# Kernel optimization log

Hardware: AMD Instinct MI355X
Metric: run time of the kernel (lower is better)

Reference implementation:

```python
"""Hybrid streaming encoder trunk: one inference step for two request groups sharing one set of weights.

Frames are grouped into chunks of CHUNK = 64 positions; every mixer is chunk-causal.
Layer pattern (DEPTH = 4): even layers = short gated conv (A) || GLA (B) as parallel head groups
behind one combined input projection and one output projection; odd layers = chunk-band softmax
attention with relative-position bias and QK-norm (C). Every layer ends with a dense SwiGLU FFN.
Pre-RMSNorm before every sub-layer.

Inputs:
  x_prompt   (BATCH, SEQ, D_MODEL)            first SEQ frames of BATCH new streams (positions 0..SEQ-1)
  x_sample   (DEC_BATCH, DEC_SEQ, D_MODEL)    next frames of running streams (positions PAST_LEN..)
  state_conv (N_EVEN, DEC_BATCH, 2, CONV_DIM) last 2 conv-input rows of mixer A per even layer
  state_gla  (N_EVEN, DEC_BATCH, GLA_HEADS, GLA_HEAD_K, GLA_HEAD_V) GLA matrix state per even layer
  cache_k / cache_v (N_ODD, DEC_BATCH, min(8*CHUNK, PAST_LEN), ATT_HEADS, ATT_HEAD_DIM)
             newest K (QK-normed) / V rows of mixer C per odd layer
  followed by the weights.
Output tuple:
  (y_prompt (BATCH, SEQ, D_MODEL),
   y_sample (DEC_BATCH, DEC_SEQ, D_MODEL),
   conv_prompt (N_EVEN, BATCH, 2, CONV_DIM), gla_prompt (N_EVEN, BATCH, GLA_HEADS, GLA_HEAD_K, GLA_HEAD_V),
   k_prompt, v_prompt (N_ODD, BATCH, min(8*CHUNK, SEQ), ATT_HEADS, ATT_HEAD_DIM),
   conv_sample (N_EVEN, DEC_BATCH, 2, CONV_DIM), gla_sample (N_EVEN, DEC_BATCH, GLA_HEADS, GLA_HEAD_K, GLA_HEAD_V),
   k_sample, v_sample (N_ODD, DEC_BATCH, min(8*CHUNK, PAST_LEN), ATT_HEADS, ATT_HEAD_DIM))
"""
import jax, jax.numpy as jnp
from jax import lax
import numpy as np

D_MODEL = 1024
BATCH = 4
SEQ = 4096
DEPTH = 4
DEC_BATCH = 8
DEC_SEQ = 64
PAST_LEN = 4096

CHUNK = 64
N_EVEN = (DEPTH + 1) // 2
N_ODD = DEPTH // 2
EPS = 1e-6
NEG_INF = -1e30
CONV_DIM = D_MODEL // 2
CONV_WIDTH = 3
GLA_HEADS = 4
GLA_DV = D_MODEL // 2
GLA_DK = GLA_DV // 2
GLA_HEAD_V = GLA_DV // GLA_HEADS
GLA_HEAD_K = GLA_DK // GLA_HEADS
GATE_RANK = 16
GATE_NORM = 16.0
MIX_AB = CONV_DIM + GLA_DV
IN_SIZES = (CONV_DIM, CONV_DIM, CONV_DIM, GLA_DK, GLA_DK, GLA_DV, GLA_DV, GATE_RANK)
IN_AB = sum(IN_SIZES)
ATT_HEADS = 16
ATT_HEAD_DIM = 64
ATT_DIM = ATT_HEADS * ATT_HEAD_DIM
N_PREV_CHUNKS = 8
BAND_ROWS = N_PREV_CHUNKS * CHUNK
MAX_REL = 256
REL_SIZE = MAX_REL + CHUNK
D_FF = ((8 * D_MODEL // 3 + 255) // 256) * 256


def rms_norm(x, g):
    xf = x.astype(jnp.float32)
    y = xf * lax.rsqrt(jnp.mean(xf * xf, axis=-1, keepdims=True) + EPS)
    return (y * g.astype(jnp.float32)).astype(x.dtype)


def short_conv_mixer(c_gate, b_gate, h, conv_w, prev):
    T = h.shape[1]
    u = c_gate * h
    up = jnp.concatenate([prev.astype(u.dtype), u], axis=1)
    y = sum(conv_w[i] * up[:, i:i + T] for i in range(CONV_WIDTH))
    return b_gate * y, up[:, T:]


def gla_scan(q, k, v, log_a, s0):
    B, T, H, DK = q.shape
    DV = v.shape[-1]
    L = min(T, CHUNK)
    n = T // L

    def blocks(a):
        return a.reshape(B, n, L, H, a.shape[-1]).swapaxes(0, 1)

    causal = jnp.tril(jnp.ones((L, L), dtype=bool))

    def step(S, blk):
        qc, kc, vc, gc = blk
        b = jnp.cumsum(gc, axis=1)
        b_last = b[:, -1]
        q_e = qc * jnp.exp(b)
        k_e = kc * jnp.exp(-b)
        att = jnp.where(causal, jnp.einsum('bihd,bjhd->bhij', q_e, k_e), 0.0)
        o = jnp.einsum('bhij,bjhv->bihv', att, vc) + jnp.einsum('bihd,bhdv->bihv', q_e, S)
        k_dec = kc * jnp.exp(b_last[:, None] - b)
        S = jnp.exp(b_last)[..., None] * S + jnp.einsum('bjhd,bjhv->bhdv', k_dec, vc)
        return S, o

    S, o = lax.scan(step, s0.astype(jnp.float32), (blocks(q), blocks(k), blocks(v), blocks(log_a)))
    return o.swapaxes(0, 1).reshape(B, T, H, DV), S


def gla_mixer(q, k, v, g, gk_low, gk_w2, gk_b, onorm, s0):
    B, T, _ = q.shape
    f32 = jnp.float32
    shp_k = (B, T, GLA_HEADS, GLA_HEAD_K)
    shp_v = (B, T, GLA_HEADS, GLA_HEAD_V)
    qh = q.astype(f32).reshape(shp_k) * GLA_HEAD_K ** -0.5
    kh = k.astype(f32).reshape(shp_k)
    vh = v.astype(f32).reshape(shp_v)
    log_a = jax.nn.log_sigmoid((gk_low @ gk_w2 + gk_b).astype(f32)).reshape(shp_k) / GATE_NORM
    o, s_new = gla_scan(qh, kh, vh, log_a, s0)
    o = rms_norm(o, onorm) * jax.nn.silu(g.astype(f32)).reshape(shp_v)
    return o.reshape(B, T, GLA_DV).astype(q.dtype), s_new


def band_attention(q, k, v, k_hist, v_hist, pos0, rel_bias):
    B, T, H, Dh = q.shape
    W = k_hist.shape[1]
    L = min(T, CHUNK)
    n = T // L
    k_all = jnp.concatenate([k_hist.astype(k.dtype), k], axis=1)
    v_all = jnp.concatenate([v_hist.astype(v.dtype), v], axis=1)
    scale = Dh ** -0.5

    def one_block(c):
        start = c * L
        qc = lax.dynamic_slice_in_dim(q, start, L, axis=1)
        kc = lax.dynamic_slice_in_dim(k_all, start, W + L, axis=1)
        vc = lax.dynamic_slice_in_dim(v_all, start, W + L, axis=1)
        q_pos = pos0 + start + jnp.arange(L)
        k_pos = pos0 - W + start + jnp.arange(W + L)
        q_chunk = q_pos[:, None] // CHUNK
        k_chunk = k_pos[None, :] // CHUNK
        allowed = (k_pos[None, :] >= 0) & (k_chunk <= q_chunk) & (k_chunk >= q_chunk - N_PREV_CHUNKS)
        rel = jnp.clip(q_pos[:, None] - k_pos[None, :], -(CHUNK - 1), MAX_REL) + (CHUNK - 1)
        bias = rel_bias[:, rel].astype(jnp.float32)
        s = jnp.einsum('bqhd,bkhd->bhqk', qc, kc).astype(jnp.float32) * scale + bias
        p = jax.nn.softmax(jnp.where(allowed, s, NEG_INF), axis=-1).astype(vc.dtype)
        return jnp.einsum('bhqk,bkhd->bqhd', p, vc)

    out = lax.map(one_block, jnp.arange(n))
    return out.swapaxes(0, 1).reshape(B, T, H, Dh)


def swiglu_ffn(h, w_in, w_out):
    gate, up = jnp.split(h @ w_in, 2, axis=-1)
    return (jax.nn.silu(gate) * up) @ w_out


def trunk(x, pos0, keep_rows, conv_prev, gla_prev, k_hist, v_hist,
          norm_mix, norm_ffn, w_in_ab, conv_w, gla_gk_w2, gla_gk_b, gla_onorm, w_out_ab,
          w_qkv, q_norm, k_norm, rel_bias, w_o_att, w_ffn_in, w_ffn_out):
    B, T, _ = x.shape
    split_at = [int(s) for s in np.cumsum(IN_SIZES)[:-1]]
    conv_new, gla_new, k_new, v_new = [], [], [], []
    for layer in range(DEPTH):
        h = rms_norm(x, norm_mix[layer])
        if layer % 2 == 0:
            e = layer // 2
            c_g, b_g, hc, q, k, v, g, gk_low = jnp.split(h @ w_in_ab[e], split_at, axis=-1)
            ya, cs = short_conv_mixer(c_g, b_g, hc, conv_w[e], conv_prev[e])
            yb, ss = gla_mixer(q, k, v, g, gk_low, gla_gk_w2[e], gla_gk_b[e], gla_onorm[e], gla_prev[e])
            x = x + jnp.concatenate([ya, yb], axis=-1) @ w_out_ab[e]
            conv_new.append(cs)
            gla_new.append(ss)
        else:
            o = layer // 2
            qkv = (h @ w_qkv[o]).reshape(B, T, 3, ATT_HEADS, ATT_HEAD_DIM)
            q = rms_norm(qkv[:, :, 0], q_norm[o])
            k = rms_norm(qkv[:, :, 1], k_norm[o])
            v = qkv[:, :, 2]
            att = band_attention(q, k, v, k_hist[o], v_hist[o], pos0, rel_bias[o])
            x = x + att.reshape(B, T, ATT_DIM) @ w_o_att[o]
            k_new.append(jnp.concatenate([k_hist[o].astype(k.dtype), k], axis=1)[:, -keep_rows:])
            v_new.append(jnp.concatenate([v_hist[o].astype(v.dtype), v], axis=1)[:, -keep_rows:])
        x = x + swiglu_ffn(rms_norm(x, norm_ffn[layer]), w_ffn_in[layer], w_ffn_out[layer])
    return x, jnp.stack(conv_new), jnp.stack(gla_new), jnp.stack(k_new), jnp.stack(v_new)


def setup_inputs(seed: int = 0) -> dict:
    key = jax.random.key(seed)
    ks = jax.random.split(key, 24)

    def nrm(k, shape, scale):
        return jax.random.normal(k, shape, jnp.float32) * scale

    win_rows = min(BAND_ROWS, PAST_LEN)
    return {
        "x_prompt": nrm(ks[0], (BATCH, SEQ, D_MODEL), 1.0),
        "x_sample": nrm(ks[1], (DEC_BATCH, DEC_SEQ, D_MODEL), 1.0),
        "state_conv": nrm(ks[2], (N_EVEN, DEC_BATCH, CONV_WIDTH - 1, CONV_DIM), 1.0),
        "state_gla": nrm(ks[3], (N_EVEN, DEC_BATCH, GLA_HEADS, GLA_HEAD_K, GLA_HEAD_V), 0.5),
        "cache_k": nrm(ks[4], (N_ODD, DEC_BATCH, win_rows, ATT_HEADS, ATT_HEAD_DIM), 1.0),
        "cache_v": nrm(ks[5], (N_ODD, DEC_BATCH, win_rows, ATT_HEADS, ATT_HEAD_DIM), 1.0),
        "norm_mix": 1.0 + nrm(ks[6], (DEPTH, D_MODEL), 0.02),
        "norm_ffn": 1.0 + nrm(ks[7], (DEPTH, D_MODEL), 0.02),
        "w_in_ab": nrm(ks[8], (N_EVEN, D_MODEL, IN_AB), D_MODEL ** -0.5),
        "conv_w": nrm(ks[9], (N_EVEN, CONV_WIDTH, CONV_DIM), CONV_WIDTH ** -0.5),
        "gla_gk_w2": nrm(ks[10], (N_EVEN, GATE_RANK, GLA_DK), GATE_RANK ** -0.5),
        "gla_gk_b": nrm(ks[11], (N_EVEN, GLA_DK), 0.1),
        "gla_onorm": 1.0 + nrm(ks[12], (N_EVEN, GLA_HEAD_V), 0.02),
        "w_out_ab": nrm(ks[13], (N_EVEN, MIX_AB, D_MODEL), MIX_AB ** -0.5),
        "w_qkv": nrm(ks[14], (N_ODD, D_MODEL, 3 * ATT_DIM), D_MODEL ** -0.5),
        "q_norm": 1.0 + nrm(ks[15], (N_ODD, ATT_HEAD_DIM), 0.02),
        "k_norm": 1.0 + nrm(ks[16], (N_ODD, ATT_HEAD_DIM), 0.02),
        "rel_bias": nrm(ks[17], (N_ODD, ATT_HEADS, REL_SIZE), 0.1),
        "w_o_att": nrm(ks[18], (N_ODD, ATT_DIM, D_MODEL), ATT_DIM ** -0.5),
        "w_ffn_in": nrm(ks[19], (DEPTH, D_MODEL, 2 * D_FF), D_MODEL ** -0.5),
        "w_ffn_out": nrm(ks[20], (DEPTH, D_FF, D_MODEL), D_FF ** -0.5),
    }


def reference(x_prompt, x_sample, state_conv, state_gla, cache_k, cache_v,
              norm_mix, norm_ffn, w_in_ab, conv_w, gla_gk_w2, gla_gk_b, gla_onorm, w_out_ab,
              w_qkv, q_norm, k_norm, rel_bias, w_o_att, w_ffn_in, w_ffn_out):
    B, T, _ = x_prompt.shape
    dt = x_prompt.dtype
    conv0 = jnp.zeros((N_EVEN, B, CONV_WIDTH - 1, CONV_DIM), dt)
    gla0 = jnp.zeros((N_EVEN, B, GLA_HEADS, GLA_HEAD_K, GLA_HEAD_V), jnp.float32)
    kv0 = jnp.zeros((N_ODD, B, BAND_ROWS, ATT_HEADS, ATT_HEAD_DIM), dt)
    y_prompt, conv_p, gla_p, k_p, v_p = trunk(
        x_prompt, 0, min(BAND_ROWS, T), conv0, gla0, kv0, kv0,
        norm_mix, norm_ffn, w_in_ab, conv_w, gla_gk_w2, gla_gk_b, gla_onorm, w_out_ab,
        w_qkv, q_norm, k_norm, rel_bias, w_o_att, w_ffn_in, w_ffn_out)
    y_sample, conv_s, gla_s, k_s, v_s = trunk(
        x_sample, PAST_LEN, cache_k.shape[2], state_conv, state_gla, cache_k, cache_v,
        norm_mix, norm_ffn, w_in_ab, conv_w, gla_gk_w2, gla_gk_b, gla_onorm, w_out_ab,
        w_qkv, q_norm, k_norm, rel_bias, w_o_att, w_ffn_in, w_ffn_out)
    return (y_prompt, y_sample, conv_p, gla_p, k_p, v_p, conv_s, gla_s, k_s, v_s)
```

## Files before the change

### kernel.hip

```cpp
#include <hip/hip_runtime.h>
#include <hip/hip_cooperative_groups.h>
#include <cstdio>
#include <cstdint>
namespace cg = cooperative_groups;
namespace pg8 {
#define PG8_LAS __attribute__((address_space(3)))
typedef unsigned short bf16_t;
typedef short bf16x8 __attribute__((ext_vector_type(8)));
typedef float f32x4 __attribute__((ext_vector_type(4)));
typedef unsigned u32x4 __attribute__((ext_vector_type(4)));
constexpr int BM = 256, BK = 64, HALF = 128, HTB = HALF * BK * 2  , STAGE_BYTES = 8 * HTB, NXCD = 8, WGM = 8;

__host__ __device__ __forceinline__ int lds_byte(int r, int c) { const int st = (r >> 4) * 2 + (c >> 5), rr = r & 15, cc = c & 31, ob = rr * 64 + cc * 2; return st * 1024 + (ob ^ (((ob >> 9) & 1) << 5)); }
__host__ __device__ __forceinline__ void stage_rc(int b, int& R, int& C) { const int st = b / 1024, sb = b % 1024, swz = sb ^ (((sb >> 9) & 1) << 5); R = (st >> 1) * 16 + swz / 64; C = (st & 1) * 32 + (swz % 64) / 2; }
__host__ __device__ __forceinline__ int perm32(int rho) { const int n = rho >> 4, i = rho & 15; return 8 * (i >> 2) + 4 * n + (i & 3); }

struct Unit { int pm, pn; };
struct Gemm { const bf16_t* A; const bf16_t* Bt; int M, N, K; };

struct StaticOrder {
    int nM, nN, nwg, G, c;
    __host__ __device__ void init(int M, int N, int G_, int c_) { nM = M / BM; nN = N / BM; nwg = nM * nN; G = G_; c = c_; }
    __host__ __device__ bool next(int i, Unit& u) const {
        const long L = (long)i * G + c; if (L >= nwg) return false;
        int wgid = (int)L; { const int q = nwg / NXCD, r = nwg % NXCD, xcd = wgid % NXCD, off = wgid / NXCD; wgid = (xcd < r ? xcd * (q + 1) : r * (q + 1) + (xcd - r) * q) + off; }
        const int nig = WGM * nN, gid = wgid / nig, fm = gid * WGM, gsz = (nM - fm) < WGM ? (nM - fm) : WGM;
        u.pm = fm + ((wgid % nig) % gsz); u.pn = (wgid % nig) / gsz; return true;
    }
    __device__ __forceinline__ void a_ready(const Unit&) const {}
    __device__ __forceinline__ void done(const Unit&) const {}
};
__device__ __forceinline__ unsigned cvt_pk_bf16(float lo, float hi) { unsigned r; asm volatile("v_cvt_pk_bf16_f32 %0, %1, %2" : "=v"(r) : "v"(lo), "v"(hi)); return r; }
typedef float f32x2 __attribute__((ext_vector_type(2)));
__device__ __forceinline__ float rinv_of(const float* ssq, int row) { const f32x4* q = (const f32x4*)(ssq + (size_t)row * 16); const f32x4 a = q[0], b = q[1], c = q[2], d = q[3];
    const f32x4 s = (a + b) + (c + d); return rsqrtf(((s[0] + s[1]) + (s[2] + s[3])) * (1.0f / 1024.0f) + 1e-6f); }
__device__ __forceinline__ u32x4 pack8(const f32x4& a, const f32x4& b) { u32x4 w; w.x = cvt_pk_bf16(a[0], a[1]); w.y = cvt_pk_bf16(a[2], a[3]); w.z = cvt_pk_bf16(b[0], b[1]); w.w = cvt_pk_bf16(b[2], b[3]); return w; }

struct EpiRowScale {
    static constexpr bool PERM = true, AFTER_DRAIN = false;
    bf16_t* O; int ldc; const float* ssq;
    __device__ __forceinline__ void operator()(const f32x4 (&acc)[2][2][4][2], const Unit& u, int wr, int wc, int fr, int fq) const {
        const int row0 = u.pm * BM + wr * 64 + fr, col0 = u.pn * BM + wc * 32 + 8 * fq;
#pragma unroll
        for (int ai = 0; ai < 2; ++ai)
#pragma unroll
            for (int m = 0; m < 4; ++m) { const int row = row0 + ai * HALF + m * 16; const float ri = rinv_of(ssq, row); bf16_t* rowp = O + (size_t)row * ldc + col0;
#pragma unroll
                for (int bj = 0; bj < 2; ++bj) { const f32x4 v0 = acc[ai][bj][m][0] * ri, v1 = acc[ai][bj][m][1] * ri; *(u32x4*)(rowp + bj * HALF) = pack8(v0, v1); } }
    }
};

struct EpiQKV {
    static constexpr bool PERM = true, AFTER_DRAIN = false;
    bf16_t* O; const float* ssq; const float* qn; const float* kn; float* kp; float* vp; float* ks; float* vs;
    __device__ __forceinline__ void operator()(const f32x4 (&acc)[2][2][4][2], const Unit& u, int wr, int wc, int fr, int fq) const {
        const int t = u.pn >> 2;
        const int row0 = u.pm * BM + wr * 64 + fr, lcol0 = u.pn * BM + wc * 64 + 8 * fq;
        const float* wsrc = (t == 0 ? qn : kn) + 8 * fq;
#pragma unroll
        for (int ai = 0; ai < 2; ++ai)
#pragma unroll
            for (int m = 0; m < 4; ++m) { const int row = row0 + ai * HALF + m * 16; const float ri = rinv_of(ssq, row);
                f32x4 v[2][2]; float ss = 0.f;
#pragma unroll
                for (int bj = 0; bj < 2; ++bj)
#pragma unroll
                    for (int n = 0; n < 2; ++n) { v[bj][n] = acc[ai][bj][m][n] * ri; const f32x4 x = v[bj][n]; ss += (x[0] * x[0] + x[1] * x[1]) + (x[2] * x[2] + x[3] * x[3]); }
                if (t < 2) { ss += __shfl_xor(ss, 16); ss += __shfl_xor(ss, 32); const float r2 = rsqrtf(ss * (1.0f / 64.0f) + 1e-6f);
#pragma unroll
                    for (int bj = 0; bj < 2; ++bj)
#pragma unroll
                        for (int n = 0; n < 2; ++n) v[bj][n] = v[bj][n] * r2 * *(const f32x4*)(wsrc + 32 * bj + 4 * n); }
                bf16_t* rowp = O + (size_t)row * 3072 + lcol0;
#pragma unroll
                for (int bj = 0; bj < 2; ++bj) *(u32x4*)(rowp + 32 * bj) = pack8(v[bj][0], v[bj][1]);
                if (t >= 1) { float* dst = nullptr;
                    if (row < 16384) { const int b = row >> 12, tt = row & 4095; if (tt >= 3584) dst = (t == 1 ? kp : vp) + ((size_t)(b * 512 + tt - 3584) * 1024); }
                    else { const int rs = row - 16384, b = rs >> 6, tt = rs & 63; dst = (t == 1 ? ks : vs) + ((size_t)(b * 512 + 448 + tt) * 1024); }
                    if (dst) { dst += (lcol0 & 1023);
#pragma unroll
                        for (int bj = 0; bj < 2; ++bj) { *(f32x4*)(dst + 32 * bj) = v[bj][0]; *(f32x4*)(dst + 32 * bj + 4) = v[bj][1]; } } }
            }
    }
};

struct EpiResid {
    static constexpr bool PERM = false, AFTER_DRAIN = false;
    float* X; bf16_t* XB; float* ssq_next;
    __device__ __forceinline__ void operator()(const f32x4 (&acc)[2][2][4][2], const Unit& u, int wr, int wc, int fr, int fq) const {
        typedef unsigned u32x2 __attribute__((ext_vector_type(2)));
        const int row0 = u.pm * BM + wr * 64 + fr, col0 = u.pn * BM + wc * 32 + 4 * fq;
#pragma unroll
        for (int ai = 0; ai < 2; ++ai)
#pragma unroll
            for (int m = 0; m < 4; ++m) { const int row = row0 + ai * HALF + m * 16; float* xr = X + (size_t)row * 1024 + col0; bf16_t* br = XB + (size_t)row * 1024 + col0; float ss = 0.f;
#pragma unroll
                for (int bj = 0; bj < 2; ++bj)
#pragma unroll
                    for (int n = 0; n < 2; ++n) { const f32x4 x = *(const f32x4*)(xr + bj * HALF + n * 16) + acc[ai][bj][m][n]; *(f32x4*)(xr + bj * HALF + n * 16) = x;
                        ss += (x[0] * x[0] + x[1] * x[1]) + (x[2] * x[2] + x[3] * x[3]); u32x2 w; w.x = cvt_pk_bf16(x[0], x[1]); w.y = cvt_pk_bf16(x[2], x[3]); *(u32x2*)(br + bj * HALF + n * 16) = w; }
                ss += __shfl_xor(ss, 16); ss += __shfl_xor(ss, 32);
                if (fq == 0) ssq_next[(size_t)row * 16 + u.pn * 4 + wc] = ss;
                asm volatile("" ::: "memory"); }
    }
};

struct EpiSwiGLU {
    static constexpr bool PERM = true, AFTER_DRAIN = false;
    bf16_t* H; const float* ssq;
    __device__ __forceinline__ void operator()(const f32x4 (&acc)[2][2][4][2], const Unit& u, int wr, int wc, int fr, int fq) const {
        const int row0 = u.pm * BM + wr * 64 + fr, col0 = u.pn * HALF + wc * 32 + 8 * fq;
#pragma unroll
        for (int ai = 0; ai < 2; ++ai)
#pragma unroll
            for (int m = 0; m < 4; ++m) { const int row = row0 + ai * HALF + m * 16; const float ri = rinv_of(ssq, row); f32x4 h[2];
#pragma unroll
                for (int n = 0; n < 2; ++n) { const f32x4 g = acc[ai][0][m][n] * ri, up = acc[ai][1][m][n] * ri;
#pragma unroll
                    for (int j = 0; j < 4; ++j) h[n][j] = g[j] * __builtin_amdgcn_rcpf(1.0f + __expf(-g[j])) * up[j]; }
                *(u32x4*)(H + (size_t)row * 2816 + col0) = pack8(h[0], h[1]); }
    }
};

template <class Epi, class Sched, bool ALIGN_EPI = false, bool SP2 = false>
__device__ __forceinline__ void gemm_phase(PG8_LAS unsigned char* lds, const Gemm g, const Sched& S, const Epi& E) {
    int tid_; asm volatile("v_mbcnt_lo_u32_b32 %0, -1, 0\n\tv_mbcnt_hi_u32_b32 %0, -1, %0" : "=v"(tid_)); tid_ += __builtin_amdgcn_readfirstlane(threadIdx.x >> 6) * 64;
    const int tid = tid_, wid = __builtin_amdgcn_readfirstlane(tid >> 6), lane = tid & 63, wr = wid >> 2, wc = wid & 3, fr = lane & 15, fq = lane >> 4;
    const int K = g.K, nt = K / BK;
    unsigned voffA[2], voffB[2];
#pragma unroll
    for (int i = 0; i < 2; ++i) { int R, C; stage_rc(tid * 16 + i * 8192, R, C); const int Rb = Epi::PERM ? ((R & ~31) + perm32(R & 31)) : R;
        voffA[i] = (unsigned)(R * K + C) * 2u; voffB[i] = (unsigned)(Rb * K + C) * 2u; }
    const size_t kstep = (size_t)(BK * 2);
    const size_t hstep = (size_t)HALF * K * 2;
    const size_t tstep = 2 * hstep;
    const unsigned ldsw = (unsigned)wid * 1024u;
    const int aoff = lds_byte(wr * 64 + fr, fq * 8), boff = lds_byte(wc * 32 + fr, fq * 8);
#define PG8_SA(b, h) (((b) * 2 + (h)) * HTB)
#define PG8_SB(b, h) ((4 + (b) * 2 + (h)) * HTB)
#define PG8_STAGE(bufoff, gbase, voff) do { _Pragma("unroll") for (int _i = 0; _i < 2; ++_i) \
        __builtin_amdgcn_global_load_lds((const unsigned*)((const char*)(gbase) + (voff)[_i]), (PG8_LAS unsigned*)(lds + (bufoff) + ldsw + _i * 8192), 16, 0, 0); } while (0)
#define PG8_LDA(dst, b, h) do { _Pragma("unroll") for (int m = 0; m < 4; ++m) _Pragma("unroll") for (int k = 0; k < 2; ++k) dst[m][k] = *(const PG8_LAS bf16x8*)(lds + PG8_SA(b, h) + aoff + m * 2048 + k * 1024); } while (0)
#define PG8_LDB(dst, b, h) do { _Pragma("unroll") for (int n = 0; n < 2; ++n) _Pragma("unroll") for (int k = 0; k < 2; ++k) dst[n][k] = *(const PG8_LAS bf16x8*)(lds + PG8_SB(b, h) + boff + n * 2048 + k * 1024); } while (0)
#define PG8_MMA(ai, bj, At, Bt) do { __builtin_amdgcn_s_setprio(1); _Pragma("unroll") for (int m = 0; m < 4; ++m) _Pragma("unroll") for (int n = 0; n < 2; ++n) _Pragma("unroll") for (int k = 0; k < 2; ++k) \
        acc[ai][bj][m][n] = __builtin_amdgcn_mfma_f32_16x16x32_bf16(Bt[n][k], At[m][k], acc[ai][bj][m][n], 0, 0, 0); __builtin_amdgcn_s_setprio(0); } while (0)
#define PG8_WAIT_V(n) asm volatile("s_waitcnt vmcnt(" #n ")" ::: "memory")
#define PG8_WAIT_L(n) asm volatile("s_waitcnt lgkmcnt(" #n ")" ::: "memory")
#define PG8_BAR __builtin_amdgcn_s_barrier()
#define PG8_SCHED __builtin_amdgcn_sched_barrier(0)
    Unit cur, nxt; int ui = 0;
    if (!S.next(0, cur)) return;
    f32x4 acc[2][2][4][2];
#pragma unroll
    for (int a = 0; a < 2; ++a)
#pragma unroll
        for (int b = 0; b < 2; ++b)
#pragma unroll
            for (int m = 0; m < 4; ++m)
#pragma unroll
                for (int n = 0; n < 2; ++n) acc[a][b][m][n] = (f32x4){0.f, 0.f, 0.f, 0.f};
    bf16x8 At[4][2], B0[2][2], B1[2][2];
    const char* cA = (const char*)g.A + (size_t)cur.pm * tstep; const char* cB = (const char*)g.Bt + (size_t)cur.pn * tstep;
    S.a_ready(cur);
    if constexpr (SP2) {
        PG8_STAGE(PG8_SB(0, 0), cB, voffB); PG8_STAGE(PG8_SB(0, 1), cB + hstep, voffB); PG8_STAGE(PG8_SA(0, 0), cA, voffA); PG8_STAGE(PG8_SA(0, 1), cA + hstep, voffA);
        if (wr == 1) PG8_BAR;
        PG8_WAIT_V(2); PG8_BAR;
        PG8_STAGE(PG8_SB(1, 0), cB + kstep, voffB); PG8_STAGE(PG8_SA(1, 0), cA + kstep, voffA); PG8_STAGE(PG8_SB(1, 1), cB + hstep + kstep, voffB);
        PG8_WAIT_V(6); PG8_BAR;
    } else {
        PG8_STAGE(PG8_SB(0, 0), cB, voffB); PG8_STAGE(PG8_SA(0, 0), cA, voffA); PG8_STAGE(PG8_SB(0, 1), cB + hstep, voffB); PG8_STAGE(PG8_SA(0, 1), cA + hstep, voffA);
        if (wr == 1) PG8_BAR;
        PG8_WAIT_V(4); PG8_BAR;
        PG8_STAGE(PG8_SB(1, 0), cB + kstep, voffB); PG8_STAGE(PG8_SA(1, 0), cA + kstep, voffA); PG8_STAGE(PG8_SB(1, 1), cB + hstep + kstep, voffB);
        PG8_WAIT_V(6); PG8_BAR;
    }
    for (;;) {
        const bool has_next = S.next(ui + 1, nxt);
        const char* nA = has_next ? (const char*)g.A + (size_t)nxt.pm * tstep : cA; const char* nB = has_next ? (const char*)g.Bt + (size_t)nxt.pn * tstep : cB;
        for (int t = 0; t < nt; t += 2) {
            const bool last = (t == nt - 2);
            const char* a1 = cA + (size_t)(t + 1) * kstep;
            const char* a2 = last ? nA : cA + (size_t)(t + 2) * kstep; const char* b2 = last ? nB : cB + (size_t)(t + 2) * kstep;
            const char* a3 = a2 + kstep; const char* b3 = b2 + kstep;
            if (last && has_next) S.a_ready(nxt);
            if constexpr (SP2) {
            PG8_LDB(B0, 0, 0); PG8_LDB(B1, 0, 1); PG8_SCHED; PG8_LDA(At, 0, 0); PG8_STAGE(PG8_SA(1, 1), a1 + hstep, voffA);
            PG8_WAIT_V(8); PG8_WAIT_L(0); PG8_BAR; PG8_MMA(0, 0, At, B0); PG8_MMA(0, 1, At, B1); PG8_BAR; PG8_SCHED;
            PG8_LDA(At, 0, 1); PG8_STAGE(PG8_SB(0, 0), b2, voffB); PG8_STAGE(PG8_SB(0, 1), b2 + hstep, voffB); PG8_STAGE(PG8_SA(0, 0), a2, voffA);
            PG8_WAIT_V(8); PG8_WAIT_L(0); PG8_BAR; PG8_MMA(1, 0, At, B0); PG8_MMA(1, 1, At, B1); PG8_BAR; PG8_SCHED;
            PG8_LDB(B0, 1, 0); PG8_LDB(B1, 1, 1); PG8_SCHED; PG8_LDA(At, 1, 0); PG8_STAGE(PG8_SA(0, 1), a2 + hstep, voffA);
            PG8_WAIT_V(8); PG8_WAIT_L(0); PG8_BAR; PG8_MMA(0, 0, At, B0); PG8_MMA(0, 1, At, B1); PG8_BAR; PG8_SCHED;
            PG8_LDA(At, 1, 1); PG8_STAGE(PG8_SB(1, 0), b3, voffB); PG8_STAGE(PG8_SB(1, 1), b3 + hstep, voffB); PG8_STAGE(PG8_SA(1, 0), a3, voffA);
            PG8_WAIT_V(8); PG8_WAIT_L(0); PG8_BAR; PG8_MMA(1, 0, At, B0); PG8_MMA(1, 1, At, B1); PG8_BAR; PG8_SCHED;
            } else {
            PG8_LDB(B0, 0, 0); PG8_SCHED; PG8_LDA(At, 0, 0); PG8_STAGE(PG8_SA(1, 1), a1 + hstep, voffA);
            PG8_WAIT_L(8); PG8_BAR; PG8_WAIT_L(0); PG8_MMA(0, 0, At, B0); PG8_BAR; PG8_SCHED;
            PG8_LDB(B1, 0, 1); PG8_STAGE(PG8_SB(0, 0), b2, voffB);
            PG8_BAR; PG8_WAIT_L(0); PG8_MMA(0, 1, At, B1); PG8_BAR;
            PG8_LDA(At, 0, 1); PG8_STAGE(PG8_SA(0, 0), a2, voffA);
            PG8_BAR; PG8_WAIT_L(0); PG8_MMA(1, 0, At, B0); PG8_BAR; PG8_SCHED;
            PG8_STAGE(PG8_SB(0, 1), b2 + hstep, voffB);
            PG8_WAIT_V(6); PG8_BAR; PG8_MMA(1, 1, At, B1); PG8_BAR;
            PG8_LDB(B0, 1, 0); PG8_SCHED; PG8_LDA(At, 1, 0); PG8_STAGE(PG8_SA(0, 1), a2 + hstep, voffA);
            PG8_WAIT_L(8); PG8_BAR; PG8_WAIT_L(0); PG8_MMA(0, 0, At, B0); PG8_BAR; PG8_SCHED;
            PG8_LDB(B1, 1, 1); PG8_STAGE(PG8_SB(1, 0), b3, voffB);
            PG8_BAR; PG8_WAIT_L(0); PG8_MMA(0, 1, At, B1); PG8_BAR;
            PG8_LDA(At, 1, 1); PG8_STAGE(PG8_SA(1, 0), a3, voffA);
            PG8_BAR; PG8_WAIT_L(0); PG8_MMA(1, 0, At, B0); PG8_BAR; PG8_SCHED;
            PG8_STAGE(PG8_SB(1, 1), b3 + hstep, voffB);
            PG8_WAIT_V(6); PG8_BAR; PG8_MMA(1, 1, At, B1); PG8_BAR;
            }
        }
        if constexpr (ALIGN_EPI) { if (wr == 0) PG8_BAR; }
        if constexpr (!Epi::AFTER_DRAIN) { E(acc, cur, wr, wc, fr, fq); S.done(cur); }
        if (!has_next) break;
#pragma unroll
        for (int a = 0; a < 2; ++a)
#pragma unroll
            for (int b = 0; b < 2; ++b)
#pragma unroll
                for (int m = 0; m < 4; ++m)
#pragma unroll
                    for (int n = 0; n < 2; ++n) acc[a][b][m][n] = (f32x4){0.f, 0.f, 0.f, 0.f};
        cur = nxt; cA = nA; cB = nB; ++ui;
        if constexpr (ALIGN_EPI) { if (wr == 1) PG8_BAR; }
    }
    PG8_WAIT_V(0);
    if constexpr (!ALIGN_EPI) { if (wr == 0) PG8_BAR; }
    PG8_BAR;
    if constexpr (Epi::AFTER_DRAIN) { E.fused(acc, cur, wr, wc, fr, fq, lds, wid, lane); S.done(cur); }
#undef PG8_SA
#undef PG8_SB
#undef PG8_STAGE
#undef PG8_LDA
#undef PG8_LDB
#undef PG8_MMA
#undef PG8_WAIT_V
#undef PG8_WAIT_L
#undef PG8_BAR
#undef PG8_SCHED
}
}

#define LAS __attribute__((address_space(3)))
typedef unsigned short bf16;
typedef float f32x4 __attribute__((ext_vector_type(4)));
typedef unsigned u32x4 __attribute__((ext_vector_type(4)));
typedef unsigned u32x2 __attribute__((ext_vector_type(2)));
typedef short bf16x8 __attribute__((ext_vector_type(8)));
typedef short s16x4 __attribute__((ext_vector_type(4)));

constexpr int DM = 1024, TP = 16384, TS = 512, TT = TP + TS, NCHUNK = TT / 64;
constexpr int N_IN = 3328, N_IN_SRC = 3088, N_QKV = 3072, N_FF2 = 5632, DFF = 2816;
constexpr int C_CG = 0, C_BG = 512, C_HC = 1024, C_Q = 1536, C_K = 1792, C_V = 2048, C_G = 2560, C_GK = 3072;
constexpr int NGLA = NCHUNK * 4;
constexpr int NATT = NCHUNK * 16;
// ... 54 lines not shown
        for (int i = 0; i < 32; ++i) wv_[i] *= gs[k0 + 2 * i + (lane >> 5)]; }
#pragma unroll
    for (int i = 0; i < 32; ++i) scr[(2 * i + (lane >> 5)) * 33 + (lane & 31)] = wv_[i];
    LDS_WAIT();
    const int c = lane & 7;
#pragma unroll
    for (int j = 0; j < 4; ++j) { const int n = (lane >> 3) + 8 * j; const LAS float* s = scr + (8 * c) * 33 + n;
        u32x4 o; o.x = pk2(s[0 * 33], s[1 * 33]); o.y = pk2(s[2 * 33], s[3 * 33]); o.z = pk2(s[4 * 33], s[5 * 33]); o.w = pk2(s[6 * 33], s[7 * 33]);
        *(u32x4*)(WT + (size_t)(n0d + n) * K + k0 + 8 * c) = o; }
    LDS_WAIT();
}

__device__ __forceinline__ void prologue(const Params& p, LAS unsigned char* lds, int gw, int NGW, int gtid, int NT, int wave, int lane) {
    LAS float* scr = (LAS float*)(lds + wave * WAVE_LDS);
    unsigned char* ws = p.ws;
    constexpr int I_IN = 16 * (N_IN / 32), I_QKV = 16 * (N_QKV / 32), I_FFI = 16 * (N_FF2 / 32), I_FFO = (DFF / 64) * 32, I_SQ = 16 * 32;
    constexpr int NITEMS = 2 * I_IN + 2 * I_QKV + 4 * I_FFI + 4 * I_FFO + 2 * I_SQ + 2 * I_SQ;
    for (int it = gw; it < NITEMS; it += NGW) {
        int r = it;
        if (r < 2 * I_IN) { const int e = r / I_IN; r -= e * I_IN; transpose_item(p.in[8] + (size_t)e * 1024 * N_IN_SRC, 1024, N_IN_SRC, N_IN, (bf16*)(ws + W_IN) + (size_t)e * N_IN * 1024, p.in[6] + (2 * e) * 1024, 0, scr, r, lane); continue; } r -= 2 * I_IN;
        if (r < 2 * I_QKV) { const int o = r / I_QKV; r -= o * I_QKV; transpose_item(p.in[14] + (size_t)o * 1024 * N_QKV, 1024, N_QKV, N_QKV, (bf16*)(ws + W_QKV) + (size_t)o * N_QKV * 1024, p.in[6] + (2 * o + 1) * 1024, 1, scr, r, lane); continue; } r -= 2 * I_QKV;
        if (r < 4 * I_FFI) { const int l = r / I_FFI; r -= l * I_FFI; transpose_item(p.in[19] + (size_t)l * 1024 * N_FF2, 1024, N_FF2, N_FF2, (bf16*)(ws + W_FFI) + (size_t)l * N_FF2 * 1024, p.in[7] + l * 1024, 2, scr, r, lane); continue; } r -= 4 * I_FFI;
        if (r < 4 * I_FFO) { const int l = r / I_FFO; r -= l * I_FFO; transpose_item(p.in[20] + (size_t)l * DFF * 1024, DFF, 1024, 1024, (bf16*)(ws + W_FFO) + (size_t)l * 1024 * DFF, nullptr, 0, scr, r, lane); continue; } r -= 4 * I_FFO;
        if (r < 2 * I_SQ) { const int e = r / I_SQ; r -= e * I_SQ; transpose_item(p.in[13] + (size_t)e * 1024 * 1024, 1024, 1024, 1024, (bf16*)(ws + W_OUT) + (size_t)e * 1024 * 1024, nullptr, 0, scr, r, lane); continue; } r -= 2 * I_SQ;
        { const int o = r / I_SQ; r -= o * I_SQ; transpose_item(p.in[18] + (size_t)o * 1024 * 1024, 1024, 1024, 1024, (bf16*)(ws + W_O) + (size_t)o * 1024 * 1024, nullptr, 0, scr, r, lane); }
    }
    float* ssq = (float*)(ws + W_SSQ); bf16* xb = (bf16*)(ws + W_XB);
    for (int m = gw; m < TT; m += NGW) {
        const float* src = (m < TP) ? p.in[0] + (size_t)m * DM : p.in[1] + (size_t)(m - TP) * DM;
        const f32x4* s4 = (const f32x4*)src + lane; f32x4 v[4]; float ss = 0.f;
#pragma unroll
        for (int j = 0; j < 4; ++j) { v[j] = s4[64 * j]; ss += (v[j][0] * v[j][0] + v[j][1] * v[j][1]) + (v[j][2] * v[j][2] + v[j][3] * v[j][3]); }
        ss = wave_sum(ss);
        f32x4* o4 = (f32x4*)(p.out + (size_t)m * DM) + lane; u32x2* b2 = (u32x2*)(xb + (size_t)m * DM) + lane;
#pragma unroll
        for (int j = 0; j < 4; ++j) { o4[64 * j] = v[j]; u32x2 w; w.x = pk2(v[j][0], v[j][1]); w.y = pk2(v[j][2], v[j][3]); b2[64 * j] = w; }
        if (lane < 16) ssq[(size_t)m * 16 + lane] = (lane == 0) ? ss : 0.f;
    }
    constexpr int PER = 448 * 256, NCP = 2 * 8 * PER;
    for (int i0 = gtid; i0 < 2 * NCP; i0 += 4 * NT) { f32x4 v[4];
#pragma unroll
        for (int q = 0; q < 4; ++q) { const int i = i0 + q * NT; if (i < 2 * NCP) { const int t = i / NCP, j = i % NCP, ob = j / PER, rem = j % PER; v[q] = *((const f32x4*)(p.in[4 + t] + ((size_t)ob * 512 + 64) * 1024) + rem); } }
#pragma unroll
        for (int q = 0; q < 4; ++q) { const int i = i0 + q * NT; if (i < 2 * NCP) { const int t = i / NCP, j = i % NCP, ob = j / PER, rem = j % PER; *((f32x4*)(p.out + (t ? O_VS : O_KS) + (size_t)ob * 512 * 1024) + rem) = v[q]; } } }
}

__device__ __forceinline__ void unpack8(const u32x4& w, float* f) { f[0] = bflo(w.x); f[1] = bfhi(w.x); f[2] = bflo(w.y); f[3] = bfhi(w.y); f[4] = bflo(w.z); f[5] = bfhi(w.z); f[6] = bflo(w.w); f[7] = bfhi(w.w); }
__device__ __forceinline__ void conv_u(const bf16* proj, int row, int c, float* u) {
    float a[8], b[8]; unpack8(*(const u32x4*)(proj + (size_t)row * N_IN + C_CG + c), a); unpack8(*(const u32x4*)(proj + (size_t)row * N_IN + C_HC + c), b);
#pragma unroll
    for (int k = 0; k < 8; ++k) u[k] = a[k] * b[k];
}
__device__ __forceinline__ void conv_phase(const Params& p, int e, int gtid, int NT) {
    const bf16* proj = (const bf16*)(p.ws + W_PROJ); bf16* mix = (bf16*)(p.ws + W_MIX);
    const float* cw = p.in[9] + e * 3 * 512;
    for (int idx = gtid; idx < TT * 64; idx += NT) {
        const int row = idx >> 6, c = (idx & 63) * 8;
        int b, t, T; const float* prev = nullptr; float* st;
        if (row < TP) { b = row >> 12; t = row & 4095; T = 4096; st = p.out + O_CONVP + (size_t)((e * 4 + b) * 2) * 512; }
        else { const int rs = row - TP; b = rs >> 6; t = rs & 63; T = 64; prev = p.in[2] + (size_t)((e * 8 + b) * 2) * 512; st = p.out + O_CONVS + (size_t)((e * 8 + b) * 2) * 512; }
        float u2[8], u1[8], u0[8];
        conv_u(proj, row, c, u2);
        if (t >= 1) conv_u(proj, row - 1, c, u1); else {
#pragma unroll
            for (int k = 0; k < 8; ++k) u1[k] = prev ? prev[512 + c + k] : 0.f; }
        if (t >= 2) conv_u(proj, row - 2, c, u0); else {
#pragma unroll
            for (int k = 0; k < 8; ++k) u0[k] = prev ? prev[t * 512 + c + k] : 0.f; }
        float bg[8]; unpack8(*(const u32x4*)(proj + (size_t)row * N_IN + C_BG + c), bg);
// ... 370 lines not shown
    extern __shared__ __attribute__((aligned(16))) unsigned char lds_raw[];
    LAS unsigned char* lds = (LAS unsigned char*)lds_raw;
#if !MK_SPLIT
    cg::grid_group grid = cg::this_grid();
#endif
    const int tid = threadIdx.x, lane = tid & 63, wave = __builtin_amdgcn_readfirstlane(tid >> 6), G = gridDim.x;
    const int gw = blockIdx.x * 8 + wave, NGW = G * 8, gtid = blockIdx.x * 512 + tid, NT = G * 512;
    LAS unsigned char* wl = lds + wave * WAVE_LDS;
    if (tid < 16) ((LAS unsigned*)(lds + LDS_CTL))[tid] = 0u;
    __syncthreads();
    XcdBarrier bar = xcd_barrier_post((unsigned*)(p.ws + W_BAR), (volatile LAS unsigned*)(lds + LDS_CTL));
    unsigned char* ws = p.ws;
    float* ssq = (float*)(ws + W_SSQ); bf16* xb = (bf16*)(ws + W_XB); bf16* proj = (bf16*)(ws + W_PROJ); bf16* mix = (bf16*)(ws + W_MIX);

#pragma unroll 1
    for (int xs_ = 0; xs_ < EXTRA_SYNCS; ++xs_) GRID_SYNC();
    PH(0) { prologue(p, lds, gw, NGW, OPQ((int)blockIdx.x * 512 + wave * 64 + LANE_NOW()), NT, wave, OPQ(LANE_NOW())); COOP_SYNC(); }
#if MK_SPLIT
    const int l_lo = layer_arg, l_hi = layer_arg + 1;
#else
    const int l_lo = 0, l_hi = 4;
#endif
#pragma unroll 1
    for (int layer = l_lo; layer < l_hi; ++layer) {
        const int e = layer >> 1;
        if ((layer & 1) == 0) {
            PH(1) { pg8::Gemm gm{xb, (const bf16*)(ws + W_IN) + (size_t)e * N_IN * 1024, TT, N_IN, 1024}; pg8::StaticOrder S; S.init(TT, N_IN, G, (int)blockIdx.x);
                pg8::EpiRowScale E{proj, N_IN, ssq + (size_t)(2 * layer) * TT * 16};
                pg8::gemm_phase<pg8::EpiRowScale, pg8::StaticOrder, true, true>(lds, gm, S, E); GRID_SYNC(); }
            PH(2) { gla_local(p, e, wl, gw, NGW, OPQ(LANE_NOW())); GRID_SYNC(); }
            PH(3) { gla_scan(p, e, OPQ((int)blockIdx.x * 512 + wave * 64 + LANE_NOW()), NT); GRID_SYNC(); }
            PH(4) { conv_phase(p, e, OPQ((int)blockIdx.x * 512 + wave * 64 + LANE_NOW()), NT); gla_out(p, e, wl, gw, NGW, OPQ(LANE_NOW())); GRID_SYNC(); }
            PH(5) { pg8::Gemm gm{mix, (const bf16*)(ws + W_OUT) + (size_t)e * 1024 * 1024, TT, 1024, 1024}; pg8::StaticOrder S; S.init(TT, 1024, G, (int)blockIdx.x);
                pg8::EpiResid E{p.out, xb, ssq + (size_t)(2 * layer + 1) * TT * 16};
                pg8::gemm_phase<pg8::EpiResid, pg8::StaticOrder, true, true>(lds, gm, S, E); GRID_SYNC(); }
        } else {
            PH(6) { cache_to_bf16(p, e, OPQ((int)blockIdx.x * 512 + wave * 64 + LANE_NOW()), NT);
                pg8::Gemm gm{xb, (const bf16*)(ws + W_QKV) + (size_t)e * N_QKV * 1024, TT, N_QKV, 1024}; pg8::StaticOrder S; S.init(TT, N_QKV, G, (int)blockIdx.x);
                pg8::EpiQKV E{proj, ssq + (size_t)(2 * layer) * TT * 16, p.in[15] + e * 64, p.in[16] + e * 64,
                              p.out + O_KP + (size_t)e * 4 * 512 * 1024, p.out + O_VP + (size_t)e * 4 * 512 * 1024, p.out + O_KS + (size_t)e * 8 * 512 * 1024, p.out + O_VS + (size_t)e * 8 * 512 * 1024};
                pg8::gemm_phase<pg8::EpiQKV, pg8::StaticOrder, true, true>(lds, gm, S, E); GRID_SYNC(); }
            PH(7) { attn_phase(p, e, wl, gw, NGW, OPQ(LANE_NOW())); GRID_SYNC(); }
            PH(8) { pg8::Gemm gm{mix, (const bf16*)(ws + W_O) + (size_t)e * 1024 * 1024, TT, 1024, 1024}; pg8::StaticOrder S; S.init(TT, 1024, G, (int)blockIdx.x);
                pg8::EpiResid E{p.out, xb, ssq + (size_t)(2 * layer + 1) * TT * 16};
                pg8::gemm_phase<pg8::EpiResid, pg8::StaticOrder, true, true>(lds, gm, S, E); GRID_SYNC(); }
        }
        PH(9) { pg8::Gemm gm{xb, (const bf16*)(ws + W_FFI) + (size_t)layer * N_FF2 * 1024, TT, N_FF2, 1024}; pg8::StaticOrder S; S.init(TT, N_FF2, G, (int)blockIdx.x);
            pg8::EpiSwiGLU E{proj, ssq + (size_t)(2 * layer + 1) * TT * 16};
            pg8::gemm_phase<pg8::EpiSwiGLU, pg8::StaticOrder, true, true>(lds, gm, S, E); GRID_SYNC(); }
        PH(10) { pg8::Gemm gm{proj, (const bf16*)(ws + W_FFO) + (size_t)layer * 1024 * DFF, TT, 1024, DFF}; pg8::StaticOrder S; S.init(TT, 1024, G, (int)blockIdx.x);
            pg8::EpiResid E{p.out, xb, ssq + (size_t)(2 * layer + 2) * TT * 16};
            pg8::gemm_phase<pg8::EpiResid, pg8::StaticOrder, true, true>(lds, gm, S, E);
            if (layer < 3) GRID_SYNC(); }
    }
}

extern "C" void kernel_launch(void* const* d_in, const int* in_sizes, int n_in, void* d_out, int out_size, void* d_ws, size_t ws_size, hipStream_t stream) {
    static int grid = 0;
    if (grid == 0) {
        if (n_in != 21 || (size_t)out_size != O_END || ws_size < W_END) { fprintf(stderr, "kernel_launch: unexpected shapes (n_in %d, out %d, ws %zu, need %zu)\n", n_in, out_size, ws_size, (size_t)W_END); grid = -1; return; }
        int dev = 0, cus = 0, per_cu = 0;
        hipGetDevice(&dev); hipDeviceGetAttribute(&cus, hipDeviceAttributeMultiprocessorCount, dev);
        if (hipFuncSetAttribute((const void*)mega_fwd, hipFuncAttributeMaxDynamicSharedMemorySize, LDS_BYTES) != hipSuccess) { fprintf(stderr, "kernel_launch: hipFuncSetAttribute failed\n"); grid = -1; return; }
        if (hipOccupancyMaxActiveBlocksPerMultiprocessor(&per_cu, (const void*)mega_fwd, 512, LDS_BYTES) != hipSuccess || per_cu < 1) { fprintf(stderr, "kernel_launch: occupancy query says %d\n", per_cu); (void)hipGetLastError(); per_cu = 1; }
        grid = cus * per_cu;
    }
    if (grid < 0) return;
    Params p{};
    for (int i = 0; i < 21; ++i) p.in[i] = (const float*)d_in[i];
    p.out = (float*)d_out; p.ws = (unsigned char*)d_ws;
#if MK_SPLIT
    hipLaunchKernelGGL(mega_fwd, dim3(grid), dim3(512), LDS_BYTES, stream, p, 0, 0);
    for (int layer = 0; layer < 4; ++layer) {
        if ((layer & 1) == 0) { for (int ph = 1; ph <= 5; ++ph) hipLaunchKernelGGL(mega_fwd, dim3(grid), dim3(512), LDS_BYTES, stream, p, ph, layer); }
        else { for (int ph = 6; ph <= 8; ++ph) hipLaunchKernelGGL(mega_fwd, dim3(grid), dim3(512), LDS_BYTES, stream, p, ph, layer); }
        for (int ph = 9; ph <= 10; ++ph) hipLaunchKernelGGL(mega_fwd, dim3(grid), dim3(512), LDS_BYTES, stream, p, ph, layer);
    }
#else
    if (hipMemsetAsync((char*)d_ws + W_BAR, 0, 16384, stream) != hipSuccess) { fprintf(stderr, "kernel_launch: memset failed\n"); return; }
    int ph = -1, la = 0;
    void* args[] = {&p, &ph, &la};
    hipError_t err = hipLaunchCooperativeKernel((const void*)mega_fwd, dim3(grid), dim3(512), args, LDS_BYTES, stream);
    if (err != hipSuccess) fprintf(stderr, "kernel_launch: cooperative launch failed: %s (grid %d)\n", hipGetErrorString(err), grid);
#endif
// ... 2 lines not shown
```

Baseline: 3.069 ms.

## Keep residual stream in bf16 and seed GEMM accumulators from it

Residual GEMM epilogues no longer read and write an fp32 residual buffer; the accumulator is initialised from the bf16 residual copy and only the final layer writes fp32 output. Embedding no longer writes the fp32 copy. Epilogues also prefetch the per-row RMS scales before the store loop. This cuts large fp32 global traffic per residual add, at the cost of rounding the residual stream to bf16 every sub-layer, which reduces accuracy.

```diff
diff --git a/kernel.hip b/kernel.hip
--- a/kernel.hip
+++ b/kernel.hip
@@ -36,15 +36,31 @@
     const f32x4 s = (a + b) + (c + d); return rsqrtf(((s[0] + s[1]) + (s[2] + s[3])) * (1.0f / 1024.0f) + 1e-6f); }
 __device__ __forceinline__ u32x4 pack8(const f32x4& a, const f32x4& b) { u32x4 w; w.x = cvt_pk_bf16(a[0], a[1]); w.y = cvt_pk_bf16(a[2], a[3]); w.z = cvt_pk_bf16(b[0], b[1]); w.w = cvt_pk_bf16(b[2], b[3]); return w; }
 
+__device__ __forceinline__ void acc_zero(f32x4 (&acc)[2][2][4][2]) {
+#pragma unroll
+    for (int a = 0; a < 2; ++a)
+#pragma unroll
+        for (int b = 0; b < 2; ++b)
+#pragma unroll
+            for (int m = 0; m < 4; ++m)
+#pragma unroll
+                for (int n = 0; n < 2; ++n) acc[a][b][m][n] = (f32x4){0.f, 0.f, 0.f, 0.f};
+}
 struct EpiRowScale {
     static constexpr bool PERM = true, AFTER_DRAIN = false;
     bf16_t* O; int ldc; const float* ssq;
+    __device__ __forceinline__ void init(f32x4 (&acc)[2][2][4][2], const Unit&, int, int, int, int) const { acc_zero(acc); }
     __device__ __forceinline__ void operator()(const f32x4 (&acc)[2][2][4][2], const Unit& u, int wr, int wc, int fr, int fq) const {
         const int row0 = u.pm * BM + wr * 64 + fr, col0 = u.pn * BM + wc * 32 + 8 * fq;
+        float ri8[2][4];
 #pragma unroll
         for (int ai = 0; ai < 2; ++ai)
 #pragma unroll
-            for (int m = 0; m < 4; ++m) { const int row = row0 + ai * HALF + m * 16; const float ri = rinv_of(ssq, row); bf16_t* rowp = O + (size_t)row * ldc + col0;
+            for (int m = 0; m < 4; ++m) ri8[ai][m] = rinv_of(ssq, row0 + ai * HALF + m * 16);
+#pragma unroll
+        for (int ai = 0; ai < 2; ++ai)
+#pragma unroll
+            for (int m = 0; m < 4; ++m) { const int row = row0 + ai * HALF + m * 16; const float ri = ri8[ai][m]; bf16_t* rowp = O + (size_t)row * ldc + col0;
 #pragma unroll
                 for (int bj = 0; bj < 2; ++bj) { const f32x4 v0 = acc[ai][bj][m][0] * ri, v1 = acc[ai][bj][m][1] * ri; *(u32x4*)(rowp + bj * HALF) = pack8(v0, v1); } }
     }
@@ -53,14 +69,17 @@
 struct EpiQKV {
     static constexpr bool PERM = true, AFTER_DRAIN = false;
     bf16_t* O; const float* ssq; const float* qn; const float* kn; float* kp; float* vp; float* ks; float* vs;
+    __device__ __forceinline__ void init(f32x4 (&acc)[2][2][4][2], const Unit&, int, int, int, int) const { acc_zero(acc); }
     __device__ __forceinline__ void operator()(const f32x4 (&acc)[2][2][4][2], const Unit& u, int wr, int wc, int fr, int fq) const {
         const int t = u.pn >> 2;
         const int row0 = u.pm * BM + wr * 64 + fr, lcol0 = u.pn * BM + wc * 64 + 8 * fq;
         const float* wsrc = (t == 0 ? qn : kn) + 8 * fq;
 #pragma unroll
-        for (int ai = 0; ai < 2; ++ai)
-#pragma unroll
-            for (int m = 0; m < 4; ++m) { const int row = row0 + ai * HALF + m * 16; const float ri = rinv_of(ssq, row);
+        for (int ai = 0; ai < 2; ++ai) { float ri4[4];
+#pragma unroll
+            for (int m = 0; m < 4; ++m) ri4[m] = rinv_of(ssq, row0 + ai * HALF + m * 16);
+#pragma unroll
+            for (int m = 0; m < 4; ++m) { const int row = row0 + ai * HALF + m * 16; const float ri = ri4[m];
                 f32x4 v[2][2]; float ss = 0.f;
 #pragma unroll
                 for (int bj = 0; bj < 2; ++bj)
@@ -80,40 +99,58 @@
                     if (dst) { dst += (lcol0 & 1023);
 #pragma unroll
                         for (int bj = 0; bj < 2; ++bj) { *(f32x4*)(dst + 32 * bj) = v[bj][0]; *(f32x4*)(dst + 32 * bj + 4) = v[bj][1]; } } }
-            }
+            } }
     }
 };
 
 struct EpiResid {
     static constexpr bool PERM = false, AFTER_DRAIN = false;
-    float* X; bf16_t* XB; float* ssq_next;
+    float* Y; bf16_t* XB; float* ssq_next;
+    __device__ __forceinline__ void init(f32x4 (&acc)[2][2][4][2], const Unit& u, int wr, int wc, int fr, int fq) const {
+        typedef unsigned u32x2 __attribute__((ext_vector_type(2)));
+        const int row0 = u.pm * BM + wr * 64 + fr, col0 = u.pn * BM + wc * 32 + 4 * fq;
+#pragma unroll
+        for (int ai = 0; ai < 2; ++ai)
+#pragma unroll
+            for (int m = 0; m < 4; ++m) { const bf16_t* br = XB + (size_t)(row0 + ai * HALF + m * 16) * 1024 + col0;
+#pragma unroll
+                for (int bj = 0; bj < 2; ++bj)
+#pragma unroll
+                    for (int n = 0; n < 2; ++n) { const u32x2 w = *(const u32x2*)(br + bj * HALF + n * 16);
+                        acc[ai][bj][m][n] = (f32x4){__uint_as_float(w.x << 16), __uint_as_float(w.x & 0xffff0000u), __uint_as_float(w.y << 16), __uint_as_float(w.y & 0xffff0000u)}; } }
+    }
     __device__ __forceinline__ void operator()(const f32x4 (&acc)[2][2][4][2], const Unit& u, int wr, int wc, int fr, int fq) const {
         typedef unsigned u32x2 __attribute__((ext_vector_type(2)));
         const int row0 = u.pm * BM + wr * 64 + fr, col0 = u.pn * BM + wc * 32 + 4 * fq;
 #pragma unroll
         for (int ai = 0; ai < 2; ++ai)
 #pragma unroll
-            for (int m = 0; m < 4; ++m) { const int row = row0 + ai * HALF + m * 16; float* xr = X + (size_t)row * 1024 + col0; bf16_t* br = XB + (size_t)row * 1024 + col0; float ss = 0.f;
+            for (int m = 0; m < 4; ++m) { const int row = row0 + ai * HALF + m * 16; bf16_t* br = XB + (size_t)row * 1024 + col0; float ss = 0.f;
 #pragma unroll
                 for (int bj = 0; bj < 2; ++bj)
 #pragma unroll
-                    for (int n = 0; n < 2; ++n) { const f32x4 x = *(const f32x4*)(xr + bj * HALF + n * 16) + acc[ai][bj][m][n]; *(f32x4*)(xr + bj * HALF + n * 16) = x;
+                    for (int n = 0; n < 2; ++n) { const f32x4 x = acc[ai][bj][m][n]; if (Y) *(f32x4*)(Y + (size_t)row * 1024 + col0 + bj * HALF + n * 16) = x;
                         ss += (x[0] * x[0] + x[1] * x[1]) + (x[2] * x[2] + x[3] * x[3]); u32x2 w; w.x = cvt_pk_bf16(x[0], x[1]); w.y = cvt_pk_bf16(x[2], x[3]); *(u32x2*)(br + bj * HALF + n * 16) = w; }
                 ss += __shfl_xor(ss, 16); ss += __shfl_xor(ss, 32);
-                if (fq == 0) ssq_next[(size_t)row * 16 + u.pn * 4 + wc] = ss;
-                asm volatile("" ::: "memory"); }
+                if (fq == 0) ssq_next[(size_t)row * 16 + u.pn * 4 + wc] = ss; }
     }
 };
 
 struct EpiSwiGLU {
     static constexpr bool PERM = true, AFTER_DRAIN = false;
     bf16_t* H; const float* ssq;
+    __device__ __forceinline__ void init(f32x4 (&acc)[2][2][4][2], const Unit&, int, int, int, int) const { acc_zero(acc); }
     __device__ __forceinline__ void operator()(const f32x4 (&acc)[2][2][4][2], const Unit& u, int wr, int wc, int fr, int fq) const {
         const int row0 = u.pm * BM + wr * 64 + fr, col0 = u.pn * HALF + wc * 32 + 8 * fq;
+        float ri8[2][4];
 #pragma unroll
         for (int ai = 0; ai < 2; ++ai)
 #pragma unroll
-            for (int m = 0; m < 4; ++m) { const int row = row0 + ai * HALF + m * 16; const float ri = rinv_of(ssq, row); f32x4 h[2];
+            for (int m = 0; m < 4; ++m) ri8[ai][m] = rinv_of(ssq, row0 + ai * HALF + m * 16);
+#pragma unroll
+        for (int ai = 0; ai < 2; ++ai)
+#pragma unroll
+            for (int m = 0; m < 4; ++m) { const int row = row0 + ai * HALF + m * 16; const float ri = ri8[ai][m]; f32x4 h[2];
 #pragma unroll
                 for (int n = 0; n < 2; ++n) { const f32x4 g = acc[ai][0][m][n] * ri, up = acc[ai][1][m][n] * ri;
 #pragma unroll
@@ -151,14 +188,7 @@
     Unit cur, nxt; int ui = 0;
     if (!S.next(0, cur)) return;
     f32x4 acc[2][2][4][2];
-#pragma unroll
-    for (int a = 0; a < 2; ++a)
-#pragma unroll
-        for (int b = 0; b < 2; ++b)
-#pragma unroll
-            for (int m = 0; m < 4; ++m)
-#pragma unroll
-                for (int n = 0; n < 2; ++n) acc[a][b][m][n] = (f32x4){0.f, 0.f, 0.f, 0.f};
+    E.init(acc, cur, wr, wc, fr, fq);
     bf16x8 At[4][2], B0[2][2], B1[2][2];
     const char* cA = (const char*)g.A + (size_t)cur.pm * tstep; const char* cB = (const char*)g.Bt + (size_t)cur.pn * tstep;
     S.a_ready(cur);
@@ -215,14 +245,7 @@
         if constexpr (ALIGN_EPI) { if (wr == 0) PG8_BAR; }
         if constexpr (!Epi::AFTER_DRAIN) { E(acc, cur, wr, wc, fr, fq); S.done(cur); }
         if (!has_next) break;
-#pragma unroll
-        for (int a = 0; a < 2; ++a)
-#pragma unroll
-            for (int b = 0; b < 2; ++b)
-#pragma unroll
-                for (int m = 0; m < 4; ++m)
-#pragma unroll
-                    for (int n = 0; n < 2; ++n) acc[a][b][m][n] = (f32x4){0.f, 0.f, 0.f, 0.f};
+        E.init(acc, nxt, wr, wc, fr, fq);
         cur = nxt; cA = nA; cB = nB; ++ui;
         if constexpr (ALIGN_EPI) { if (wr == 1) PG8_BAR; }
     }
@@ -343,9 +366,9 @@
 #pragma unroll
         for (int j = 0; j < 4; ++j) { v[j] = s4[64 * j]; ss += (v[j][0] * v[j][0] + v[j][1] * v[j][1]) + (v[j][2] * v[j][2] + v[j][3] * v[j][3]); }
         ss = wave_sum(ss);
-        f32x4* o4 = (f32x4*)(p.out + (size_t)m * DM) + lane; u32x2* b2 = (u32x2*)(xb + (size_t)m * DM) + lane;
-#pragma unroll
-        for (int j = 0; j < 4; ++j) { o4[64 * j] = v[j]; u32x2 w; w.x = pk2(v[j][0], v[j][1]); w.y = pk2(v[j][2], v[j][3]); b2[64 * j] = w; }
+        u32x2* b2 = (u32x2*)(xb + (size_t)m * DM) + lane;
+#pragma unroll
+        for (int j = 0; j < 4; ++j) { u32x2 w; w.x = pk2(v[j][0], v[j][1]); w.y = pk2(v[j][2], v[j][3]); b2[64 * j] = w; }
         if (lane < 16) ssq[(size_t)m * 16 + lane] = (lane == 0) ? ss : 0.f;
     }
     constexpr int PER = 448 * 256, NCP = 2 * 8 * PER;
@@ -782,7 +805,7 @@
             PH(3) { gla_scan(p, e, OPQ((int)blockIdx.x * 512 + wave * 64 + LANE_NOW()), NT); GRID_SYNC(); }
             PH(4) { conv_phase(p, e, OPQ((int)blockIdx.x * 512 + wave * 64 + LANE_NOW()), NT); gla_out(p, e, wl, gw, NGW, OPQ(LANE_NOW())); GRID_SYNC(); }
             PH(5) { pg8::Gemm gm{mix, (const bf16*)(ws + W_OUT) + (size_t)e * 1024 * 1024, TT, 1024, 1024}; pg8::StaticOrder S; S.init(TT, 1024, G, (int)blockIdx.x);
-                pg8::EpiResid E{p.out, xb, ssq + (size_t)(2 * layer + 1) * TT * 16};
+                pg8::EpiResid E{nullptr, xb, ssq + (size_t)(2 * layer + 1) * TT * 16};
                 pg8::gemm_phase<pg8::EpiResid, pg8::StaticOrder, true, true>(lds, gm, S, E); GRID_SYNC(); }
         } else {
             PH(6) { cache_to_bf16(p, e, OPQ((int)blockIdx.x * 512 + wave * 64 + LANE_NOW()), NT);
@@ -792,14 +815,14 @@
                 pg8::gemm_phase<pg8::EpiQKV, pg8::StaticOrder, true, true>(lds, gm, S, E); GRID_SYNC(); }
             PH(7) { attn_phase(p, e, wl, gw, NGW, OPQ(LANE_NOW())); GRID_SYNC(); }
             PH(8) { pg8::Gemm gm{mix, (const bf16*)(ws + W_O) + (size_t)e * 1024 * 1024, TT, 1024, 1024}; pg8::StaticOrder S; S.init(TT, 1024, G, (int)blockIdx.x);
-                pg8::EpiResid E{p.out, xb, ssq + (size_t)(2 * layer + 1) * TT * 16};
+                pg8::EpiResid E{nullptr, xb, ssq + (size_t)(2 * layer + 1) * TT * 16};
                 pg8::gemm_phase<pg8::EpiResid, pg8::StaticOrder, true, true>(lds, gm, S, E); GRID_SYNC(); }
         }
         PH(9) { pg8::Gemm gm{xb, (const bf16*)(ws + W_FFI) + (size_t)layer * N_FF2 * 1024, TT, N_FF2, 1024}; pg8::StaticOrder S; S.init(TT, N_FF2, G, (int)blockIdx.x);
             pg8::EpiSwiGLU E{proj, ssq + (size_t)(2 * layer + 1) * TT * 16};
             pg8::gemm_phase<pg8::EpiSwiGLU, pg8::StaticOrder, true, true>(lds, gm, S, E); GRID_SYNC(); }
         PH(10) { pg8::Gemm gm{proj, (const bf16*)(ws + W_FFO) + (size_t)layer * 1024 * DFF, TT, 1024, DFF}; pg8::StaticOrder S; S.init(TT, 1024, G, (int)blockIdx.x);
-            pg8::EpiResid E{p.out, xb, ssq + (size_t)(2 * layer + 2) * TT * 16};
+            pg8::EpiResid E{layer == 3 ? p.out : nullptr, xb, ssq + (size_t)(2 * layer + 2) * TT * 16};
             pg8::gemm_phase<pg8::EpiResid, pg8::StaticOrder, true, true>(lds, gm, S, E);
             if (layer < 3) GRID_SYNC(); }
     }
```

After: 2.866 ms. 1.07x faster.
